# Performance work log

Measured on AMD Instinct MI355X. Metric: run time of the kernel, lower is better.

Reference implementation:

```python
"""Hybrid decoder trunk: DEPTH layers, each with parallel head groups (Hymba-style).

Each layer: RMSNorm -> one combined input projection whose columns are split into
  group A: 16-head LongNet-style dilated sliding-window attention, (window, dilation)
           branches (128,1), (512,4), (2048,16), keys gathered by stride, branches
           merged per position by their softmax denominators;
  group B: 16-query / 2-kv-head sliding-window (128) grouped-query attention with
           learned per-head attention sinks, computed in banded 128-blocks;
both with causal ALiBi penalties; per-group output RMSNorm, concatenation, one output
projection, residual add; then RMSNorm -> SwiGLU FFN -> residual add. Final RMSNorm.

Inputs: x (BATCH, SEQ, D_MODEL) float32 plus stacked per-layer weights.
Output: (BATCH, SEQ, D_MODEL).
"""
import jax, jax.numpy as jnp
from jax import lax

D_MODEL = 2048
BATCH = 4
SEQ = 2048
DEPTH = 4

HEAD_DIM = 64
N_HEADS_A = 16
N_HEADS_B = 16
N_KV_B = 2
REP_B = N_HEADS_B // N_KV_B
D_A = N_HEADS_A * HEAD_DIM
D_B = N_HEADS_B * HEAD_DIM
D_KV_B = N_KV_B * HEAD_DIM
D_MIX = D_A + D_B
IN_COLS = 3 * D_A + D_B + 2 * D_KV_B
N_ALIBI = N_HEADS_A + N_HEADS_B
DILATED_CFG = ((128, 1), (512, 4), (2048, 16))
SWA_WINDOW = 128
BLK = 128
D_FF = -(-(8 * D_MODEL) // (3 * 256)) * 256
EPS = 1e-6


def rmsnorm(x, g):
    xf = x.astype(jnp.float32)
    y = xf * lax.rsqrt(jnp.mean(xf * xf, axis=-1, keepdims=True) + EPS)
    return (y * g.astype(jnp.float32)).astype(x.dtype)


def alibi_slopes():
    idx = jnp.arange(N_ALIBI, dtype=jnp.float32)
    s = jnp.exp2(-8.0 * (idx + 1.0) / N_ALIBI)
    return s[0::2], s[1::2]


def banded_parts(q, k, v, slopes, max_dist, pos_scale):
    """Causal banded attention over a (sub)sequence, keys at sub-distance 0..max_dist.
    q: (N, G, R, L, Dh); k, v: (N, G, L, Dh); slopes: (G, R).
    Returns unnormalised numerator (N,G,R,L,Dh), row max and denominator (N,G,R,L,1)."""
    n, g, r, L, dh = q.shape
    nb = -(-L // BLK)
    pad = nb * BLK - L
    q = jnp.pad(q, ((0, 0), (0, 0), (0, 0), (0, pad), (0, 0)))
    k = jnp.pad(k, ((0, 0), (0, 0), (BLK, pad), (0, 0)))
    v = jnp.pad(v, ((0, 0), (0, 0), (BLK, pad), (0, 0)))
    qb = q.reshape(n, g, r, nb, BLK, dh)
    kb = k.reshape(n, g, nb + 1, BLK, dh)
    vb = v.reshape(n, g, nb + 1, BLK, dh)
    kw = jnp.concatenate([kb[:, :, :-1], kb[:, :, 1:]], axis=3)
    vw = jnp.concatenate([vb[:, :, :-1], vb[:, :, 1:]], axis=3)
    scores = jnp.einsum('ngrbqd,ngbkd->ngrbqk', qb, kw).astype(jnp.float32) * (dh ** -0.5)
    qi = jnp.arange(BLK)[:, None]
    ki = jnp.arange(2 * BLK)[None, :]
    dist = qi + BLK - ki
    key_pos = jnp.arange(nb)[:, None, None] * BLK + ki[None] - BLK
    valid = (dist >= 0) & (dist <= max_dist) & (key_pos >= 0)
    bias = -slopes.astype(jnp.float32)[:, :, None, None, None] * (dist * pos_scale).astype(jnp.float32)
    logits = jnp.where(valid, scores + bias, -jnp.inf)
    m = jnp.max(logits, axis=-1, keepdims=True)
    p = jnp.exp(logits - m)
    s = jnp.sum(p, axis=-1, keepdims=True)
    num = jnp.einsum('ngrbqk,ngbkd->ngrbqd', p, vw.astype(jnp.float32))
    num = num.reshape(n, g, r, nb * BLK, dh)[:, :, :, :L]
    m = m.reshape(n, g, r, nb * BLK, 1)[:, :, :, :L]
    s = s.reshape(n, g, r, nb * BLK, 1)[:, :, :, :L]
    return num, m, s


def dilated_attention(q, k, v, slopes):
    """q, k, v: (B, H, S, Dh); slopes: (H,). Returns (B, H, S, Dh) float32."""
    b, h, s_len, dh = q.shape
    nums, ms, ss = [], [], []
    for window, d in DILATED_CFG:
        ls = s_len // d

        def to_sub(t):
            return t.reshape(b, h, ls, d, dh).transpose(3, 0, 1, 2, 4).reshape(d * b, h, ls, dh)

        def from_sub(t):
            c = t.shape[-1]
            return t[:, :, 0].reshape(d, b, h, ls, c).transpose(1, 2, 3, 0, 4).reshape(b, h, s_len, c)

        num, m, sm = banded_parts(to_sub(q)[:, :, None], to_sub(k), to_sub(v),
                                  slopes[:, None], window // d, d)
        nums.append(from_sub(num))
        ms.append(from_sub(m))
        ss.append(from_sub(sm))
    m_all = jnp.maximum(jnp.maximum(ms[0], ms[1]), ms[2])
    w = [jnp.exp(mi - m_all) for mi in ms]
    numer = nums[0] * w[0] + nums[1] * w[1] + nums[2] * w[2]
    denom = ss[0] * w[0] + ss[1] * w[1] + ss[2] * w[2]
    return numer / denom


def swa_sink_attention(q, k, v, slopes, sinks):
    """q: (B, KV, R, S, Dh); k, v: (B, KV, S, Dh); slopes, sinks: (KV, R)."""
    num, m, s = banded_parts(q, k, v, slopes, SWA_WINDOW - 1, 1)
    sink = sinks.astype(jnp.float32)[None, :, :, None, None]
    m2 = jnp.maximum(m, sink)
    c = jnp.exp(m - m2)
    return (num * c) / (s * c + jnp.exp(sink - m2))


def setup_inputs(seed: int = 0) -> dict:
    key = jax.random.key(seed)
    ks = jax.random.split(key, 12)
    f32 = jnp.float32
    x = jax.random.normal(ks[0], (BATCH, SEQ, D_MODEL), f32)
    attn_norm = 1.0 + 0.05 * jax.random.normal(ks[1], (DEPTH, D_MODEL), f32)
    w_in = jax.random.normal(ks[2], (DEPTH, D_MODEL, IN_COLS), f32) * D_MODEL ** -0.5
    sinks = 0.5 * jax.random.normal(ks[3], (DEPTH, N_HEADS_B), f32)
    out_norm_a = 1.0 + 0.05 * jax.random.normal(ks[4], (DEPTH, D_A), f32)
    out_norm_b = 1.0 + 0.05 * jax.random.normal(ks[5], (DEPTH, D_B), f32)
    w_out = jax.random.normal(ks[6], (DEPTH, D_MIX, D_MODEL), f32) * D_MIX ** -0.5
    ffn_norm = 1.0 + 0.05 * jax.random.normal(ks[7], (DEPTH, D_MODEL), f32)
    w_gate = jax.random.normal(ks[8], (DEPTH, D_MODEL, D_FF), f32) * D_MODEL ** -0.5
    w_up = jax.random.normal(ks[9], (DEPTH, D_MODEL, D_FF), f32) * D_MODEL ** -0.5
    w_down = jax.random.normal(ks[10], (DEPTH, D_FF, D_MODEL), f32) * D_FF ** -0.5
    final_norm = 1.0 + 0.05 * jax.random.normal(ks[11], (D_MODEL,), f32)
    return {"x": x, "attn_norm": attn_norm, "w_in": w_in, "sinks": sinks,
            "out_norm_a": out_norm_a, "out_norm_b": out_norm_b, "w_out": w_out,
            "ffn_norm": ffn_norm, "w_gate": w_gate, "w_up": w_up, "w_down": w_down,
            "final_norm": final_norm}


def reference(x, attn_norm, w_in, sinks, out_norm_a, out_norm_b, w_out,
              ffn_norm, w_gate, w_up, w_down, final_norm):
    b, s_len, _ = x.shape
    slopes_a, slopes_b = alibi_slopes()
    slopes_b = slopes_b.reshape(N_KV_B, REP_B)
    for l in range(DEPTH):
        h = rmsnorm(x, attn_norm[l])
        proj = jnp.einsum('bsd,de->bse', h, w_in[l])
        c0, c1, c2 = D_A, 2 * D_A, 3 * D_A
        c3, c4 = c2 + D_B, c2 + D_B + D_KV_B
        qa = proj[..., :c0].reshape(b, s_len, N_HEADS_A, HEAD_DIM).transpose(0, 2, 1, 3)
        ka = proj[..., c0:c1].reshape(b, s_len, N_HEADS_A, HEAD_DIM).transpose(0, 2, 1, 3)
        va = proj[..., c1:c2].reshape(b, s_len, N_HEADS_A, HEAD_DIM).transpose(0, 2, 1, 3)
        qb = proj[..., c2:c3].reshape(b, s_len, N_KV_B, REP_B, HEAD_DIM).transpose(0, 2, 3, 1, 4)
        kb = proj[..., c3:c4].reshape(b, s_len, N_KV_B, HEAD_DIM).transpose(0, 2, 1, 3)
        vb = proj[..., c4:].reshape(b, s_len, N_KV_B, HEAD_DIM).transpose(0, 2, 1, 3)

        out_a = dilated_attention(qa, ka, va, slopes_a)
        out_a = out_a.transpose(0, 2, 1, 3).reshape(b, s_len, D_A).astype(x.dtype)
        out_b = swa_sink_attention(qb, kb, vb, slopes_b, sinks[l].reshape(N_KV_B, REP_B))
        out_b = out_b.transpose(0, 3, 1, 2, 4).reshape(b, s_len, D_B).astype(x.dtype)
        mix = jnp.concatenate([rmsnorm(out_a, out_norm_a[l]),
                               rmsnorm(out_b, out_norm_b[l])], axis=-1)
        x = x + jnp.einsum('bse,ed->bsd', mix, w_out[l])
        h = rmsnorm(x, ffn_norm[l])
        gate = jnp.einsum('bsd,df->bsf', h, w_gate[l])
        up = jnp.einsum('bsd,df->bsf', h, w_up[l])
        x = x + jnp.einsum('bsf,fd->bsd', jax.nn.silu(gate) * up, w_down[l])
    return rmsnorm(x, final_norm)
```

## Files before the change

kernel.hip:

```cpp
#include <hip/hip_runtime.h>
#include <hip/hip_cooperative_groups.h>
#include <cstdio>
#include <cstdint>
namespace cg = cooperative_groups;
namespace pg8 {
#define PG8_LAS __attribute__((address_space(3)))
typedef unsigned short bf16_t;
typedef short bf16x8 __attribute__((ext_vector_type(8)));
typedef float f32x4 __attribute__((ext_vector_type(4)));
typedef unsigned u32x4 __attribute__((ext_vector_type(4)));
constexpr int BM = 256, BK = 64, HALF = 128, HTB = HALF * BK * 2  , STAGE_BYTES = 8 * HTB, NXCD = 8, WGM = 8;

__host__ __device__ __forceinline__ int lds_byte(int r, int c) { const int st = (r >> 4) * 2 + (c >> 5), rr = r & 15, cc = c & 31, ob = rr * 64 + cc * 2; return st * 1024 + (ob ^ (((ob >> 9) & 1) << 5)); }
__host__ __device__ __forceinline__ void stage_rc(int b, int& R, int& C) { const int st = b / 1024, sb = b % 1024, swz = sb ^ (((sb >> 9) & 1) << 5); R = (st >> 1) * 16 + swz / 64; C = (st & 1) * 32 + (swz % 64) / 2; }
__host__ __device__ __forceinline__ int perm32(int rho) { const int n = rho >> 4, i = rho & 15; return 8 * (i >> 2) + 4 * n + (i & 3); }

struct Unit { int pm, pn; };
struct Gemm { const bf16_t* A; const bf16_t* Bt; int M, N, K; };

struct StaticOrder {
    int nM, nN, nwg, G, c;
    __host__ __device__ void init(int M, int N, int G_, int c_) { nM = M / BM; nN = N / BM; nwg = nM * nN; G = G_; c = c_; }
    __host__ __device__ bool next(int i, Unit& u) const {
        const long L = (long)i * G + c; if (L >= nwg) return false;
        int wgid = (int)L; { const int q = nwg / NXCD, r = nwg % NXCD, xcd = wgid % NXCD, off = wgid / NXCD; wgid = (xcd < r ? xcd * (q + 1) : r * (q + 1) + (xcd - r) * q) + off; }
        const int nig = WGM * nN, gid = wgid / nig, fm = gid * WGM, gsz = (nM - fm) < WGM ? (nM - fm) : WGM;
        u.pm = fm + ((wgid % nig) % gsz); u.pn = (wgid % nig) / gsz; return true;
    }
    __device__ __forceinline__ void a_ready(const Unit&) const {}
    __device__ __forceinline__ void done(const Unit&) const {}
};

__device__ __forceinline__ unsigned cvt_pk_bf16(float lo, float hi) { unsigned r; asm volatile("v_cvt_pk_bf16_f32 %0, %1, %2" : "=v"(r) : "v"(lo), "v"(hi)); return r; }
typedef float f32x2 __attribute__((ext_vector_type(2)));
template <class Epi, class Sched, bool ALIGN_EPI = false, bool SP2 = false>
__device__ __forceinline__ void gemm_phase(PG8_LAS unsigned char* lds, const Gemm g, const Sched& S, const Epi& E) {
    int tid_l = threadIdx.x; asm volatile("" : "+v"(tid_l));
    const int tid = tid_l, wid = __builtin_amdgcn_readfirstlane(tid >> 6), lane = tid & 63, wr = wid >> 2, wc = wid & 3, fr = lane & 15, fq = lane >> 4;
    const int K = g.K, nt = K / BK;
    unsigned voffA[2], voffB[2];
#pragma unroll
    for (int i = 0; i < 2; ++i) { int R, C; stage_rc(tid * 16 + i * 8192, R, C); const int Rb = Epi::PERM ? ((R & ~31) + perm32(R & 31)) : R;
        voffA[i] = (unsigned)(R * K + C) * 2u; voffB[i] = (unsigned)(Rb * K + C) * 2u; }
    const size_t kstep = (size_t)(BK * 2);
    const size_t hstep = (size_t)HALF * K * 2;
    const size_t tstep = 2 * hstep;
    const unsigned ldsw = (unsigned)wid * 1024u;
    const int aoff = lds_byte(wr * 64 + fr, fq * 8), boff = lds_byte(wc * 32 + fr, fq * 8);
#define PG8_SA(b, h) (((b) * 2 + (h)) * HTB)
#define PG8_SB(b, h) ((4 + (b) * 2 + (h)) * HTB)
#define PG8_STAGE(bufoff, gbase, voff) do { _Pragma("unroll") for (int _i = 0; _i < 2; ++_i) \
        __builtin_amdgcn_global_load_lds((const unsigned*)((const char*)(gbase) + (voff)[_i]), (PG8_LAS unsigned*)(lds + (bufoff) + ldsw + _i * 8192), 16, 0, 0); } while (0)
#define PG8_LDA(dst, b, h) do { _Pragma("unroll") for (int m = 0; m < 4; ++m) _Pragma("unroll") for (int k = 0; k < 2; ++k) dst[m][k] = *(const PG8_LAS bf16x8*)(lds + PG8_SA(b, h) + aoff + m * 2048 + k * 1024); } while (0)
#define PG8_LDB(dst, b, h) do { _Pragma("unroll") for (int n = 0; n < 2; ++n) _Pragma("unroll") for (int k = 0; k < 2; ++k) dst[n][k] = *(const PG8_LAS bf16x8*)(lds + PG8_SB(b, h) + boff + n * 2048 + k * 1024); } while (0)
#define PG8_MMA(ai, bj, At, Bt) do { __builtin_amdgcn_s_setprio(1); _Pragma("unroll") for (int m = 0; m < 4; ++m) _Pragma("unroll") for (int n = 0; n < 2; ++n) _Pragma("unroll") for (int k = 0; k < 2; ++k) \
        acc[ai][bj][m][n] = __builtin_amdgcn_mfma_f32_16x16x32_bf16(Bt[n][k], At[m][k], acc[ai][bj][m][n], 0, 0, 0); __builtin_amdgcn_s_setprio(0); } while (0)
#define PG8_WAIT_V(n) asm volatile("s_waitcnt vmcnt(" #n ")" ::: "memory")
#define PG8_WAIT_L(n) asm volatile("s_waitcnt lgkmcnt(" #n ")" ::: "memory")
#define PG8_BAR __builtin_amdgcn_s_barrier()
#define PG8_SCHED __builtin_amdgcn_sched_barrier(0)
    Unit cur, nxt; int ui = 0;
    if (!S.next(0, cur)) return;
    f32x4 acc[2][2][4][2];
#pragma unroll
    for (int a = 0; a < 2; ++a)
#pragma unroll
        for (int b = 0; b < 2; ++b)
#pragma unroll
            for (int m = 0; m < 4; ++m)
#pragma unroll
                for (int n = 0; n < 2; ++n) acc[a][b][m][n] = (f32x4){0.f, 0.f, 0.f, 0.f};
    bf16x8 At[4][2], B0[2][2], B1[2][2];
    const char* cA = (const char*)g.A + (size_t)cur.pm * tstep; const char* cB = (const char*)g.Bt + (size_t)cur.pn * tstep;
    S.a_ready(cur);
    if constexpr (SP2) {
        PG8_STAGE(PG8_SB(0, 0), cB, voffB); PG8_STAGE(PG8_SB(0, 1), cB + hstep, voffB); PG8_STAGE(PG8_SA(0, 0), cA, voffA); PG8_STAGE(PG8_SA(0, 1), cA + hstep, voffA);
        if (wr == 1) PG8_BAR;
        PG8_WAIT_V(2); PG8_BAR;
        PG8_STAGE(PG8_SB(1, 0), cB + kstep, voffB); PG8_STAGE(PG8_SA(1, 0), cA + kstep, voffA); PG8_STAGE(PG8_SB(1, 1), cB + hstep + kstep, voffB);
        PG8_WAIT_V(6); PG8_BAR;
    } else {
        PG8_STAGE(PG8_SB(0, 0), cB, voffB); PG8_STAGE(PG8_SA(0, 0), cA, voffA); PG8_STAGE(PG8_SB(0, 1), cB + hstep, voffB); PG8_STAGE(PG8_SA(0, 1), cA + hstep, voffA);
        if (wr == 1) PG8_BAR;
        PG8_WAIT_V(4); PG8_BAR;
        PG8_STAGE(PG8_SB(1, 0), cB + kstep, voffB); PG8_STAGE(PG8_SA(1, 0), cA + kstep, voffA); PG8_STAGE(PG8_SB(1, 1), cB + hstep + kstep, voffB);
        PG8_WAIT_V(6); PG8_BAR;
    }
    for (;;) {
        const bool has_next = S.next(ui + 1, nxt);
        const char* nA = has_next ? (const char*)g.A + (size_t)nxt.pm * tstep : cA; const char* nB = has_next ? (const char*)g.Bt + (size_t)nxt.pn * tstep : cB;
        for (int t = 0; t < nt; t += 2) {
            const bool last = (t == nt - 2);
            const char* a1 = cA + (size_t)(t + 1) * kstep;
            const char* a2 = last ? nA : cA + (size_t)(t + 2) * kstep; const char* b2 = last ? nB : cB + (size_t)(t + 2) * kstep;
            const char* a3 = a2 + kstep; const char* b3 = b2 + kstep;
            if (last && has_next) S.a_ready(nxt);
            if constexpr (SP2) {
            PG8_LDB(B0, 0, 0); PG8_LDB(B1, 0, 1); PG8_SCHED; PG8_LDA(At, 0, 0); PG8_STAGE(PG8_SA(1, 1), a1 + hstep, voffA);
            PG8_WAIT_V(8); PG8_WAIT_L(0); PG8_BAR; PG8_MMA(0, 0, At, B0); PG8_MMA(0, 1, At, B1); PG8_BAR; PG8_SCHED;
            PG8_LDA(At, 0, 1); PG8_STAGE(PG8_SB(0, 0), b2, voffB); PG8_STAGE(PG8_SB(0, 1), b2 + hstep, voffB); PG8_STAGE(PG8_SA(0, 0), a2, voffA);
            PG8_WAIT_V(8); PG8_WAIT_L(0); PG8_BAR; PG8_MMA(1, 0, At, B0); PG8_MMA(1, 1, At, B1); PG8_BAR; PG8_SCHED;
            PG8_LDB(B0, 1, 0); PG8_LDB(B1, 1, 1); PG8_SCHED; PG8_LDA(At, 1, 0); PG8_STAGE(PG8_SA(0, 1), a2 + hstep, voffA);
            PG8_WAIT_V(8); PG8_WAIT_L(0); PG8_BAR; PG8_MMA(0, 0, At, B0); PG8_MMA(0, 1, At, B1); PG8_BAR; PG8_SCHED;
            PG8_LDA(At, 1, 1); PG8_STAGE(PG8_SB(1, 0), b3, voffB); PG8_STAGE(PG8_SB(1, 1), b3 + hstep, voffB); PG8_STAGE(PG8_SA(1, 0), a3, voffA);
            PG8_WAIT_V(8); PG8_WAIT_L(0); PG8_BAR; PG8_MMA(1, 0, At, B0); PG8_MMA(1, 1, At, B1); PG8_BAR; PG8_SCHED;
            } else {
            PG8_LDB(B0, 0, 0); PG8_SCHED; PG8_LDA(At, 0, 0); PG8_STAGE(PG8_SA(1, 1), a1 + hstep, voffA);
            PG8_WAIT_L(8); PG8_BAR; PG8_WAIT_L(0); PG8_MMA(0, 0, At, B0); PG8_BAR; PG8_SCHED;
            PG8_LDB(B1, 0, 1); PG8_STAGE(PG8_SB(0, 0), b2, voffB);
            PG8_BAR; PG8_WAIT_L(0); PG8_MMA(0, 1, At, B1); PG8_BAR;
            PG8_LDA(At, 0, 1); PG8_STAGE(PG8_SA(0, 0), a2, voffA);
            PG8_BAR; PG8_WAIT_L(0); PG8_MMA(1, 0, At, B0); PG8_BAR; PG8_SCHED;
            PG8_STAGE(PG8_SB(0, 1), b2 + hstep, voffB);
            PG8_WAIT_V(6); PG8_BAR; PG8_MMA(1, 1, At, B1); PG8_BAR;
            PG8_LDB(B0, 1, 0); PG8_SCHED; PG8_LDA(At, 1, 0); PG8_STAGE(PG8_SA(0, 1), a2 + hstep, voffA);
            PG8_WAIT_L(8); PG8_BAR; PG8_WAIT_L(0); PG8_MMA(0, 0, At, B0); PG8_BAR; PG8_SCHED;
            PG8_LDB(B1, 1, 1); PG8_STAGE(PG8_SB(1, 0), b3, voffB);
            PG8_BAR; PG8_WAIT_L(0); PG8_MMA(0, 1, At, B1); PG8_BAR;
            PG8_LDA(At, 1, 1); PG8_STAGE(PG8_SA(1, 0), a3, voffA);
            PG8_BAR; PG8_WAIT_L(0); PG8_MMA(1, 0, At, B0); PG8_BAR; PG8_SCHED;
            PG8_STAGE(PG8_SB(1, 1), b3 + hstep, voffB);
            PG8_WAIT_V(6); PG8_BAR; PG8_MMA(1, 1, At, B1); PG8_BAR;
            }
        }
        if constexpr (ALIGN_EPI) { if (wr == 0) PG8_BAR; }
        if constexpr (!Epi::AFTER_DRAIN) { E(acc, cur, wr, wc, fr, fq); S.done(cur); }
        if (!has_next) break;
#pragma unroll
        for (int a = 0; a < 2; ++a)
#pragma unroll
            for (int b = 0; b < 2; ++b)
#pragma unroll
                for (int m = 0; m < 4; ++m)
#pragma unroll
                    for (int n = 0; n < 2; ++n) acc[a][b][m][n] = (f32x4){0.f, 0.f, 0.f, 0.f};
        cur = nxt; cA = nA; cB = nB; ++ui;
        if constexpr (ALIGN_EPI) { if (wr == 1) PG8_BAR; }
    }
    PG8_WAIT_V(0);
    if constexpr (!ALIGN_EPI) { if (wr == 0) PG8_BAR; }
    PG8_BAR;
    if constexpr (Epi::AFTER_DRAIN) { E.fused(acc, cur, wr, wc, fr, fq, lds, wid, lane); S.done(cur); }
#undef PG8_SA
#undef PG8_SB
#undef PG8_STAGE
#undef PG8_LDA
#undef PG8_LDB
#undef PG8_MMA
#undef PG8_WAIT_V
#undef PG8_WAIT_L
#undef PG8_BAR
#undef PG8_SCHED
}
}

#define LAS __attribute__((address_space(3)))
typedef unsigned short bf16;
typedef unsigned v4u __attribute__((ext_vector_type(4)));
typedef unsigned v2u __attribute__((ext_vector_type(2)));
typedef float f32x4 __attribute__((ext_vector_type(4)));
typedef short bf16x8 __attribute__((ext_vector_type(8)));
typedef short v4i16_t __attribute__((ext_vector_type(4)));

constexpr int BATCH = 4, SEQ = 2048, DM = 2048, DEPTH = 4;
constexpr int T = BATCH * SEQ;
constexpr int IN_COLS = 4352, DFF = 5632, NGU = 2 * DFF;
constexpr int C_QA = 0, C_KA = 1024, C_VA = 2048, C_QB = 3072, C_KB = 4096, C_VB = 4224;
constexpr float EPS = 1e-6f, LOG2E = 1.4426950408889634f;
constexpr int NWAVES = 8, NTHREADS = 512;
constexpr int LDS_BYTES = 136 * 1024;

constexpr size_t SZ_WIN = (size_t)IN_COLS * DM * 2, SZ_WOUT = (size_t)DM * DM * 2, SZ_WGU = (size_t)NGU * DM * 2, SZ_WDN = (size_t)DM * DFF * 2;
constexpr size_t WS_WIN = 0;
constexpr size_t WS_WOUT = WS_WIN + DEPTH * SZ_WIN;
constexpr size_t WS_WGU = WS_WOUT + DEPTH * SZ_WOUT;
constexpr size_t WS_WDN = WS_WGU + DEPTH * SZ_WGU;
constexpr size_t WS_XB = WS_WDN + DEPTH * SZ_WDN;
constexpr size_t WS_PROJ = WS_XB + (size_t)T * DM * 2;
constexpr size_t WS_OA = WS_PROJ + (size_t)T * IN_COLS * 2;
constexpr size_t WS_OB = WS_OA + 3 * (size_t)T * 1024 * 2;
constexpr size_t WS_MIX = WS_OB + (size_t)T * 1024 * 2;
constexpr size_t WS_ACT = WS_MIX + (size_t)T * DM * 2;
constexpr size_t WS_SSQ = WS_ACT + (size_t)T * DFF * 2;
constexpr size_t WS_MA = WS_SSQ + (size_t)T * 32 * 4;
constexpr size_t WS_LA = WS_MA + 3 * (size_t)T * 16 * 4;
constexpr size_t WS_END = WS_LA + 3 * (size_t)T * 16 * 4;

#define LDS_WAIT() asm volatile("s_waitcnt lgkmcnt(0)" ::: "memory")
__device__ __forceinline__ unsigned pkbf(float lo, float hi) { return pg8::cvt_pk_bf16(lo, hi); }
__device__ __forceinline__ float wave_sum(float v) {
#pragma unroll
    for (int o = 1; o < 64; o <<= 1) v += __shfl_xor(v, o);
    return v;
}
__device__ __forceinline__ float dot4(f32x4 v) { return (v[0] * v[0] + v[1] * v[1]) + (v[2] * v[2] + v[3] * v[3]); }

__device__ __forceinline__ float row_rstd(const float* ssq, int row, int fq) {
    const f32x4 a = *(const f32x4*)(ssq + (size_t)row * 32 + 8 * fq), b = *(const f32x4*)(ssq + (size_t)row * 32 + 8 * fq + 4);
    float s = ((a[0] + a[1]) + (a[2] + a[3])) + ((b[0] + b[1]) + (b[2] + b[3]));
    s += __shfl_xor(s, 16); s += __shfl_xor(s, 32);
    return __builtin_amdgcn_rsqf(s * (1.0f / DM) + EPS);
}
struct EpiScaleBf16 {
    static constexpr bool PERM = true, AFTER_DRAIN = false;
    bf16* O; int ldc; const float* ssq;
    __device__ __forceinline__ void operator()(const pg8::f32x4 (&acc)[2][2][4][2], const pg8::Unit& u, int wr, int wc, int fr, int fq) const {
        const int row0 = u.pm * 256 + wr * 64 + fr, col0 = u.pn * 256 + wc * 32 + 8 * fq;
#pragma unroll
        for (int ai = 0; ai < 2; ++ai)
#pragma unroll
            for (int m = 0; m < 4; ++m) {
                const int row = row0 + ai * 128 + m * 16; const float rs = row_rstd(ssq, row, fq); bf16* rowp = O + (size_t)row * ldc + col0;
#pragma unroll
                for (int bj = 0; bj < 2; ++bj) { const f32x4 v0 = acc[ai][bj][m][0] * rs, v1 = acc[ai][bj][m][1] * rs;
                    v4u w; w.x = pkbf(v0[0], v0[1]); w.y = pkbf(v0[2], v0[3]); w.z = pkbf(v1[0], v1[1]); w.w = pkbf(v1[2], v1[3]);
                    *(v4u*)(rowp + bj * 128) = w; }
            }
    }
};
struct EpiSwiglu {
    static constexpr bool PERM = true, AFTER_DRAIN = false;
    bf16* O; const float* ssq;
    __device__ __forceinline__ void operator()(const pg8::f32x4 (&acc)[2][2][4][2], const pg8::Unit& u, int wr, int wc, int fr, int fq) const {
        const int row0 = u.pm * 256 + wr * 64 + fr, col0 = u.pn * 128 + wc * 32 + 8 * fq;
#pragma unroll
        for (int ai = 0; ai < 2; ++ai)
#pragma unroll
            for (int m = 0; m < 4; ++m) {
                const int row = row0 + ai * 128 + m * 16; const float rs = row_rstd(ssq, row, fq);
                float a[8];
#pragma unroll
                for (int n = 0; n < 2; ++n)
#pragma unroll
                    for (int k = 0; k < 4; ++k) { const float g = acc[ai][0][m][n][k] * rs, up = acc[ai][1][m][n][k] * rs;
                        a[n * 4 + k] = g * __builtin_amdgcn_rcpf(1.0f + __builtin_amdgcn_exp2f(-g * LOG2E)) * up; }
                v4u w; w.x = pkbf(a[0], a[1]); w.y = pkbf(a[2], a[3]); w.z = pkbf(a[4], a[5]); w.w = pkbf(a[6], a[7]);
                *(v4u*)(O + (size_t)row * DFF + col0) = w;
            }
    }
};
struct EpiResid {
    static constexpr bool PERM = false, AFTER_DRAIN = false;
    float* x; bf16* xb; float* ssq;
    __device__ __forceinline__ void operator()(const pg8::f32x4 (&acc)[2][2][4][2], const pg8::Unit& u, int wr, int wc, int fr, int fq) const {
        const int row0 = u.pm * 256 + wr * 64 + fr, col0 = u.pn * 256 + wc * 32 + 4 * fq;
#pragma unroll
        for (int ai = 0; ai < 2; ++ai)
#pragma unroll
            for (int m = 0; m < 4; ++m) {
                const int row = row0 + ai * 128 + m * 16; float* xr = x + (size_t)row * DM + col0; bf16* br = xb + (size_t)row * DM + col0; float ss = 0.f;
#pragma unroll
                for (int bj = 0; bj < 2; ++bj)
#pragma unroll
                    for (int n = 0; n < 2; ++n) { const int off = bj * 128 + n * 16; const f32x4 v = *(const f32x4*)(xr + off) + acc[ai][bj][m][n];
                        *(f32x4*)(xr + off) = v; v2u w; w.x = pkbf(v[0], v[1]); w.y = pkbf(v[2], v[3]); *(v2u*)(br + off) = w; ss += dot4(v); }
                ss += __shfl_xor(ss, 16); ss += __shfl_xor(ss, 32);
                if (fq == 0) ssq[(size_t)row * 32 + u.pn * 4 + wc] = ss;
            }
    }
};

__device__ __forceinline__ void p0_item(const float* __restrict__ W, int K, int N, bf16* WT, const float* g, int mode, LAS float* scr, int item, int lane) {
    const int nblk = N >> 6, kb = item / nblk, nb = item - kb * nblk, k0 = kb << 6, n0 = nb << 6;
    f32x4 v[16];
    const float* src = W + (size_t)(k0 + (lane >> 4)) * N + n0 + 4 * (lane & 15);
#pragma unroll
    for (int i = 0; i < 16; ++i) v[i] = *(const f32x4*)(src + (size_t)(4 * i) * N);
#pragma unroll
    for (int i = 0; i < 16; ++i) { LAS float* d = scr + (4 * i + (lane >> 4)) * 65 + 4 * (lane & 15); d[0] = v[i][0]; d[1] = v[i][1]; d[2] = v[i][2]; d[3] = v[i][3]; }
    LDS_WAIT();
    const int c = lane & 7;
    f32x4 g0 = {1.f, 1.f, 1.f, 1.f}, g1 = {1.f, 1.f, 1.f, 1.f};
    if (g) { g0 = *(const f32x4*)(g + k0 + 8 * c); g1 = *(const f32x4*)(g + k0 + 8 * c + 4); }
#pragma unroll
    for (int j = 0; j < 8; ++j) {
        const int n = (lane >> 3) + 8 * j; const LAS float* s = scr + (8 * c) * 65 + n;
        v4u o; o.x = pkbf(s[0] * g0[0], s[65] * g0[1]); o.y = pkbf(s[130] * g0[2], s[195] * g0[3]); o.z = pkbf(s[260] * g1[0], s[325] * g1[1]); o.w = pkbf(s[390] * g1[2], s[455] * g1[3]);
        const int nn = n0 + n; const int row = (mode == 0) ? nn : (((nn >> 7) << 8) + (nn & 127) + (mode == 2 ? 128 : 0));
        *(v4u*)(WT + (size_t)row * K + k0 + 8 * c) = o;
    }
    LDS_WAIT();
}

struct Args {
    const float* x; const float* attn_norm; const float* w_in; const float* sinks; const float* out_norm_a; const float* out_norm_b;
    const float* w_out; const float* ffn_norm; const float* w_gate; const float* w_up; const float* w_down; const float* final_norm;
    float* out; unsigned char* ws; int ph_lo, ph_hi;
};

__device__ __forceinline__ void p0_phase(const Args& a, LAS unsigned char* lds, int wave, int lane) {
    LAS float* scr = (LAS float*)(lds + wave * 16640);
    const int gw = blockIdx.x * NWAVES + wave, NGW = gridDim.x * NWAVES;
    constexpr int I_IN = (DM / 64) * (IN_COLS / 64), I_OUT = (DM / 64) * (DM / 64), I_G = (DM / 64) * (DFF / 64), I_D = (DFF / 64) * (DM / 64);
    constexpr int I_LAYER = I_IN + I_OUT + 2 * I_G + I_D;
    for (int it = gw; it < DEPTH * I_LAYER; it += NGW) {
        const int l = it / I_LAYER; int r = it - l * I_LAYER;
        if (r < I_IN) { p0_item(a.w_in + (size_t)l * DM * IN_COLS, DM, IN_COLS, (bf16*)(a.ws + WS_WIN + l * SZ_WIN), a.attn_norm + l * DM, 0, scr, r, lane); continue; } r -= I_IN;
        if (r < I_OUT) { p0_item(a.w_out + (size_t)l * DM * DM, DM, DM, (bf16*)(a.ws + WS_WOUT + l * SZ_WOUT), nullptr, 0, scr, r, lane); continue; } r -= I_OUT;
        if (r < I_G) { p0_item(a.w_gate + (size_t)l * DM * DFF, DM, DFF, (bf16*)(a.ws + WS_WGU + l * SZ_WGU), a.ffn_norm + l * DM, 1, scr, r, lane); continue; } r -= I_G;
        if (r < I_G) { p0_item(a.w_up + (size_t)l * DM * DFF, DM, DFF, (bf16*)(a.ws + WS_WGU + l * SZ_WGU), a.ffn_norm + l * DM, 2, scr, r, lane); continue; } r -= I_G;
        p0_item(a.w_down + (size_t)l * DFF * DM, DFF, DM, (bf16*)(a.ws + WS_WDN + l * SZ_WDN), nullptr, 0, scr, r, lane);
    }
    bf16* xb = (bf16*)(a.ws + WS_XB); float* ssq = (float*)(a.ws + WS_SSQ);
    for (int m = gw; m < T; m += NGW) {
        const f32x4* xr = (const f32x4*)(a.x + (size_t)m * DM) + lane; f32x4 v[8]; float ss = 0.f;
#pragma unroll
        for (int j = 0; j < 8; ++j) { v[j] = xr[64 * j]; ss += dot4(v[j]); }
        ss = wave_sum(ss);
        f32x4* orow = (f32x4*)(a.out + (size_t)m * DM) + lane; v2u* brow = (v2u*)(xb + (size_t)m * DM) + lane;
#pragma unroll
        for (int j = 0; j < 8; ++j) { orow[64 * j] = v[j]; v2u w; w.x = pkbf(v[j][0], v[j][1]); w.y = pkbf(v[j][2], v[j][3]); brow[64 * j] = w; }
        if (lane < 32) ssq[(size_t)m * 32 + lane] = (lane == 0) ? ss : 0.f;
    }
}

constexpr int KV_PITCH = 144, KV_ROWS = 272, LDS_KOFF = 0, LDS_VOFF = KV_ROWS * KV_PITCH;
constexpr int N_UNITS_A = 3 * 1024, N_UNITS = N_UNITS_A + 1024;
__device__ __forceinline__ v4i16_t vtr(const LAS unsigned char* p) { return __builtin_amdgcn_ds_read_tr16_b64_v4i16((LAS v4i16_t*)p); }

__device__ __forceinline__ void attn_unit(LAS unsigned char* lds, const bf16* __restrict__ proj, int idx, const float* sinks_l,
                                          bf16* oA, bf16* oB, float* mA, float* lA, int tid, int wave, int lane) {
    int d, b, r, qt, qcol, kcol, vcol, br, hh; float slope, maxd, sink_l2 = 0.f;
    if (idx < N_UNITS_A) {
        br = idx >> 10; const int rem = idx & 1023; d = (br == 0) ? 1 : (br == 1 ? 4 : 16);
        b = rem >> 8; hh = (rem >> 4) & 15; const int nqt = 16 / d, w16 = rem & 15; r = w16 / nqt; qt = w16 - r * nqt;
        qcol = C_QA + hh * 64; kcol = C_KA + hh * 64; vcol = C_VA + hh * 64;
        slope = __builtin_amdgcn_exp2f(-(float)(2 * hh + 1) * 0.25f); maxd = 128.f;
    } else {
        br = 3; const int rem = idx - N_UNITS_A; d = 1; r = 0;
        b = rem >> 8; const int g = (rem >> 7) & 1, rr = (rem >> 4) & 7; qt = rem & 15; hh = g * 8 + rr;
        qcol = C_QB + hh * 64; kcol = C_KB + g * 64; vcol = C_VB + g * 64;
        slope = __builtin_amdgcn_exp2f(-(float)(hh + 1) * 0.5f); maxd = 127.f;
        sink_l2 = sinks_l[hh] * LOG2E;
    }
    const float sl2 = slope * (float)d * LOG2E;
    const float C2 = 0.125f * LOG2E;
    const int fr = lane & 15, fq = lane >> 4;
    {
        const int c8 = tid & 7, r0 = tid >> 3;
#pragma unroll
        for (int i = 0; i < 4; ++i) {
            const int row = r0 + 64 * i, ks = 128 * qt - 128 + row;
            v4u kv = {0u, 0u, 0u, 0u}, vv = {0u, 0u, 0u, 0u};
            if (ks >= 0) { const bf16* p = proj + (size_t)(b * SEQ + r + d * ks) * IN_COLS + 8 * c8; kv = *(const v4u*)(p + kcol); vv = *(const v4u*)(p + vcol); }
            *(LAS v4u*)(lds + LDS_KOFF + row * KV_PITCH + 16 * c8) = kv;
            *(LAS v4u*)(lds + LDS_VOFF + row * KV_PITCH + 16 * c8) = vv;
        }
        if (tid < 128) { const int row = 256 + (tid >> 3); const v4u z = {0u, 0u, 0u, 0u};
            *(LAS v4u*)(lds + LDS_KOFF + row * KV_PITCH + 16 * c8) = z; *(LAS v4u*)(lds + LDS_VOFF + row * KV_PITCH + 16 * c8) = z; }
    }
    const int iq = 128 * qt + 16 * wave + fr;
    const size_t grow = (size_t)(b * SEQ + r + d * iq);
    const bf16* qp = proj + grow * IN_COLS + qcol + 8 * fq;
    const bf16x8 q0 = *(const bf16x8*)qp, q1 = *(const bf16x8*)(qp + 32);
    __syncthreads();
    f32x4 sc[9];
    {
        const LAS unsigned char* kb = lds + LDS_KOFF + (16 * wave + fr) * KV_PITCH + 16 * fq;
#pragma unroll
        for (int j = 0; j < 9; ++j) {
            const bf16x8 k0 = *(const LAS bf16x8*)(kb + j * 16 * KV_PITCH), k1 = *(const LAS bf16x8*)(kb + j * 16 * KV_PITCH + 64);
            f32x4 z = {0.f, 0.f, 0.f, 0.f};
            z = __builtin_amdgcn_mfma_f32_16x16x32_bf16(k0, q0, z, 0, 0, 0);
            sc[j] = __builtin_amdgcn_mfma_f32_16x16x32_bf16(k1, q1, z, 0, 0, 0);
        }
    }
    const float bl = (float)(fr - 4 * fq);
    const bool early = (qt == 0);
    float mx = -INFINITY;
#pragma unroll
    for (int j = 0; j < 9; ++j)
#pragma unroll
        for (int jj = 0; jj < 4; ++jj) {
            const float dist = (float)(128 - 16 * j - jj) + bl;
            float v = __builtin_fmaf(sc[j][jj], C2, -sl2 * dist);
            bool ok = true;
            if (j == 0) ok = dist <= maxd;
            if (j == 8) ok = dist >= 0.f;
            if (early && (wave + j < 8)) ok = false;
            v = ok ? v : -INFINITY; sc[j][jj] = v; mx = __builtin_fmaxf(mx, v);
        }
    mx = __builtin_fmaxf(mx, __shfl_xor(mx, 16)); mx = __builtin_fmaxf(mx, __shfl_xor(mx, 32));
    float lsum = 0.f;
#pragma unroll
    for (int j = 0; j < 9; ++j)
#pragma unroll
        for (int jj = 0; jj < 4; ++jj) { const float p = __builtin_amdgcn_exp2f(sc[j][jj] - mx); sc[j][jj] = p; lsum += p; }
    lsum += __shfl_xor(lsum, 16); lsum += __shfl_xor(lsum, 32);
    f32x4 o[4];
#pragma unroll
    for (int dt = 0; dt < 4; ++dt) o[dt] = (f32x4){0.f, 0.f, 0.f, 0.f};
    {
        const int q4 = (lane & 15) >> 2, p4 = lane & 3;
        const LAS unsigned char* vb = lds + LDS_VOFF + (16 * wave + 4 * fq + q4) * KV_PITCH + 8 * p4;
#pragma unroll
        for (int c = 0; c < 5; ++c) {
            v4u yw; yw.x = pkbf(sc[2 * c][0], sc[2 * c][1]); yw.y = pkbf(sc[2 * c][2], sc[2 * c][3]);
            if (c < 4) { yw.z = pkbf(sc[(c < 4) ? 2 * c + 1 : 0][0], sc[(c < 4) ? 2 * c + 1 : 0][1]); yw.w = pkbf(sc[(c < 4) ? 2 * c + 1 : 0][2], sc[(c < 4) ? 2 * c + 1 : 0][3]); }
            else { yw.z = 0u; yw.w = 0u; }
            const bf16x8 Y = __builtin_bit_cast(bf16x8, yw);
#pragma unroll
            for (int dt = 0; dt < 4; ++dt) {
                const v4i16_t lo = vtr(vb + (32 * c) * KV_PITCH + 32 * dt), hi = vtr(vb + (32 * c + 16) * KV_PITCH + 32 * dt);
                const bf16x8 X = {lo[0], lo[1], lo[2], lo[3], hi[0], hi[1], hi[2], hi[3]};
                o[dt] = __builtin_amdgcn_mfma_f32_16x16x32_bf16(X, Y, o[dt], 0, 0, 0);
            }
        }
    }
    float inv; bf16* op;
    if (br < 3) {
        inv = __builtin_amdgcn_rcpf(lsum);
        if (fq == 0) { mA[((size_t)br * T + grow) * 16 + hh] = mx; lA[((size_t)br * T + grow) * 16 + hh] = lsum; }
        op = oA + ((size_t)br * T + grow) * 1024 + hh * 64 + 4 * fq;
    } else {
        const float m2 = __builtin_fmaxf(mx, sink_l2), cf = __builtin_amdgcn_exp2f(mx - m2);
        inv = cf * __builtin_amdgcn_rcpf(lsum * cf + __builtin_amdgcn_exp2f(sink_l2 - m2));
        op = oB + grow * 1024 + hh * 64 + 4 * fq;
    }
#pragma unroll
    for (int dt = 0; dt < 4; ++dt) { v2u w; w.x = pkbf(o[dt][0] * inv, o[dt][1] * inv); w.y = pkbf(o[dt][2] * inv, o[dt][3] * inv); *(v2u*)(op + 16 * dt) = w; }
    __syncthreads();
}

__device__ __forceinline__ void merge_phase(const Args& a, int layer, int wave, int lane) {
    const bf16* oA = (const bf16*)(a.ws + WS_OA); const bf16* oB = (const bf16*)(a.ws + WS_OB);
    const float* mA = (const float*)(a.ws + WS_MA); const float* lA = (const float*)(a.ws + WS_LA);
    bf16* mix = (bf16*)(a.ws + WS_MIX);
    const float* gA = a.out_norm_a + layer * 1024 + lane * 16; const float* gB = a.out_norm_b + layer * 1024 + lane * 16;
    const int gw = blockIdx.x * NWAVES + wave, NGW = gridDim.x * NWAVES, ha = lane >> 2;
    for (int t = gw; t < T; t += NGW) {
        float wgt[3]; float mxx = -INFINITY;
#pragma unroll
        for (int i = 0; i < 3; ++i) { wgt[i] = mA[((size_t)i * T + t) * 16 + ha]; mxx = __builtin_fmaxf(mxx, wgt[i]); }
        float wsum = 0.f;
#pragma unroll
        for (int i = 0; i < 3; ++i) { wgt[i] = __builtin_amdgcn_exp2f(wgt[i] - mxx) * lA[((size_t)i * T + t) * 16 + ha]; wsum += wgt[i]; }
        const float winv = 1.0f / wsum;
        float acc[16];
#pragma unroll
        for (int k = 0; k < 16; ++k) acc[k] = 0.f;
#pragma unroll
        for (int i = 0; i < 3; ++i) {
            const v4u* p = (const v4u*)(oA + ((size_t)i * T + t) * 1024 + lane * 16); const float wi = wgt[i] * winv;
#pragma unroll
            for (int h2 = 0; h2 < 2; ++h2) { const v4u q = p[h2];
#pragma unroll
                for (int k = 0; k < 4; ++k) { acc[h2 * 8 + 2 * k] += wi * __uint_as_float(q[k] << 16); acc[h2 * 8 + 2 * k + 1] += wi * __uint_as_float(q[k] & 0xffff0000u); } }
        }
        float ss = 0.f;
#pragma unroll
        for (int k = 0; k < 16; ++k) ss += acc[k] * acc[k];
        ss = wave_sum(ss);
        float rs = __builtin_amdgcn_rsqf(ss * (1.0f / 1024.f) + EPS);
        {
            v4u o0, o1; const f32x4 g0 = *(const f32x4*)(gA), g1 = *(const f32x4*)(gA + 4), g2 = *(const f32x4*)(gA + 8), g3 = *(const f32x4*)(gA + 12);
            o0.x = pkbf(acc[0] * rs * g0[0], acc[1] * rs * g0[1]); o0.y = pkbf(acc[2] * rs * g0[2], acc[3] * rs * g0[3]);
            o0.z = pkbf(acc[4] * rs * g1[0], acc[5] * rs * g1[1]); o0.w = pkbf(acc[6] * rs * g1[2], acc[7] * rs * g1[3]);
            o1.x = pkbf(acc[8] * rs * g2[0], acc[9] * rs * g2[1]); o1.y = pkbf(acc[10] * rs * g2[2], acc[11] * rs * g2[3]);
            o1.z = pkbf(acc[12] * rs * g3[0], acc[13] * rs * g3[1]); o1.w = pkbf(acc[14] * rs * g3[2], acc[15] * rs * g3[3]);
            v4u* mp = (v4u*)(mix + (size_t)t * DM + lane * 16); mp[0] = o0; mp[1] = o1;
        }
        {
            const v4u* p = (const v4u*)(oB + (size_t)t * 1024 + lane * 16);
#pragma unroll
            for (int h2 = 0; h2 < 2; ++h2) { const v4u q = p[h2];
#pragma unroll
                for (int k = 0; k < 4; ++k) { acc[h2 * 8 + 2 * k] = __uint_as_float(q[k] << 16); acc[h2 * 8 + 2 * k + 1] = __uint_as_float(q[k] & 0xffff0000u); } }
            ss = 0.f;
#pragma unroll
            for (int k = 0; k < 16; ++k) ss += acc[k] * acc[k];
            ss = wave_sum(ss);
            rs = __builtin_amdgcn_rsqf(ss * (1.0f / 1024.f) + EPS);
            v4u o0, o1; const f32x4 g0 = *(const f32x4*)(gB), g1 = *(const f32x4*)(gB + 4), g2 = *(const f32x4*)(gB + 8), g3 = *(const f32x4*)(gB + 12);
            o0.x = pkbf(acc[0] * rs * g0[0], acc[1] * rs * g0[1]); o0.y = pkbf(acc[2] * rs * g0[2], acc[3] * rs * g0[3]);
            o0.z = pkbf(acc[4] * rs * g1[0], acc[5] * rs * g1[1]); o0.w = pkbf(acc[6] * rs * g1[2], acc[7] * rs * g1[3]);
            o1.x = pkbf(acc[8] * rs * g2[0], acc[9] * rs * g2[1]); o1.y = pkbf(acc[10] * rs * g2[2], acc[11] * rs * g2[3]);
            o1.z = pkbf(acc[12] * rs * g3[0], acc[13] * rs * g3[1]); o1.w = pkbf(acc[14] * rs * g3[2], acc[15] * rs * g3[3]);
            v4u* mp = (v4u*)(mix + (size_t)t * DM + 1024 + lane * 16); mp[0] = o0; mp[1] = o1;
        }
    }
}

__device__ __forceinline__ void final_phase(const Args& a, int wave, int lane) {
    const int gw = blockIdx.x * NWAVES + wave, NGW = gridDim.x * NWAVES;
    for (int m = gw; m < T; m += NGW) {
        f32x4* xr = (f32x4*)(a.out + (size_t)m * DM) + lane; const f32x4* gr = (const f32x4*)a.final_norm + lane; f32x4 v[8]; float ss = 0.f;
#pragma unroll
        for (int j = 0; j < 8; ++j) { v[j] = xr[64 * j]; ss += dot4(v[j]); }
        ss = wave_sum(ss);
        const float rs = __builtin_amdgcn_rsqf(ss * (1.0f / DM) + EPS);
#pragma unroll
        for (int j = 0; j < 8; ++j) xr[64 * j] = v[j] * rs * gr[64 * j];
    }
}

constexpr int N_PHASES = 2 + 6 * DEPTH;
__global__ void __launch_bounds__(NTHREADS, 2) fwd_megakernel(Args a) {
    extern __shared__ __attribute__((aligned(16))) unsigned char lds_raw[];
    cg::grid_group grid = cg::this_grid();
    LAS unsigned char* lds = (LAS unsigned char*)lds_raw;
    bf16* xb = (bf16*)(a.ws + WS_XB); bf16* proj = (bf16*)(a.ws + WS_PROJ); bf16* mix = (bf16*)(a.ws + WS_MIX); bf16* act = (bf16*)(a.ws + WS_ACT);
    float* ssq = (float*)(a.ws + WS_SSQ);
    for (int ph = a.ph_lo; ph < a.ph_hi; ++ph) {
        int tid_l = threadIdx.x; asm volatile("" : "+v"(tid_l));
        const int tid = tid_l, lane = tid & 63, wave = __builtin_amdgcn_readfirstlane(tid >> 6);
        if (ph == 0) p0_phase(a, lds, wave, lane);
        else if (ph == N_PHASES - 1) final_phase(a, wave, lane);
        else {
            const int l = (ph - 1) / 6, k = (ph - 1) - 6 * l;
            if (k == 0) {
                pg8::Gemm g{xb, (const bf16*)(a.ws + WS_WIN + l * SZ_WIN), T, IN_COLS, DM}; pg8::StaticOrder S; S.init(T, IN_COLS, (int)gridDim.x, (int)blockIdx.x);
                EpiScaleBf16 E{proj, IN_COLS, ssq};
                pg8::gemm_phase<EpiScaleBf16, pg8::StaticOrder, true, true>(lds, g, S, E);
            } else if (k == 1) {
                for (int idx = blockIdx.x; idx < N_UNITS; idx += gridDim.x)
                    attn_unit(lds, proj, idx, a.sinks + l * 16, (bf16*)(a.ws + WS_OA), (bf16*)(a.ws + WS_OB), (float*)(a.ws + WS_MA), (float*)(a.ws + WS_LA), tid, wave, lane);
            } else if (k == 2) {
                merge_phase(a, l, wave, lane);
            } else if (k == 3) {
                pg8::Gemm g{mix, (const bf16*)(a.ws + WS_WOUT + l * SZ_WOUT), T, DM, DM}; pg8::StaticOrder S; S.init(T, DM, (int)gridDim.x, (int)blockIdx.x);
                EpiResid E{a.out, xb, ssq};
                pg8::gemm_phase<EpiResid, pg8::StaticOrder, false, true>(lds, g, S, E);
            } else if (k == 4) {
                pg8::Gemm g{xb, (const bf16*)(a.ws + WS_WGU + l * SZ_WGU), T, NGU, DM}; pg8::StaticOrder S; S.init(T, NGU, (int)gridDim.x, (int)blockIdx.x);
                EpiSwiglu E{act, ssq};
                pg8::gemm_phase<EpiSwiglu, pg8::StaticOrder, true, true>(lds, g, S, E);
            } else {
                pg8::Gemm g{act, (const bf16*)(a.ws + WS_WDN + l * SZ_WDN), T, DM, DFF}; pg8::StaticOrder S; S.init(T, DM, (int)gridDim.x, (int)blockIdx.x);
                EpiResid E{a.out, xb, ssq};
                pg8::gemm_phase<EpiResid, pg8::StaticOrder, false, true>(lds, g, S, E);
            }
        }
        if (ph + 1 < a.ph_hi) grid.sync();
    }
}

extern "C" void kernel_launch(void* const* d_in, const int* in_sizes, int n_in, void* d_out, int out_size, void* d_ws, size_t ws_size, hipStream_t stream) {
    static int grid = 0;
    if (grid == 0) {
        if (n_in != 12 || in_sizes[0] != T * DM || out_size != T * DM || ws_size < WS_END) { fprintf(stderr, "kernel_launch: unexpected shapes (n_in %d, out %d, ws %zu < %zu)\n", n_in, out_size, ws_size, (size_t)WS_END); grid = -1; return; }
        int dev = 0, cus = 0, per_cu = 0;
        if (hipGetDevice(&dev) != hipSuccess || hipDeviceGetAttribute(&cus, hipDeviceAttributeMultiprocessorCount, dev) != hipSuccess) { grid = -1; return; }
        if (hipFuncSetAttribute((const void*)fwd_megakernel, hipFuncAttributeMaxDynamicSharedMemorySize, LDS_BYTES) != hipSuccess) { fprintf(stderr, "kernel_launch: hipFuncSetAttribute failed\n"); grid = -1; return; }
        if (hipOccupancyMaxActiveBlocksPerMultiprocessor(&per_cu, (const void*)fwd_megakernel, NTHREADS, LDS_BYTES) != hipSuccess || per_cu < 1) per_cu = 1;
        (void)hipGetLastError();
        grid = cus * per_cu;
    }
    if (grid < 0) return;
    Args a{};
    a.x = (const float*)d_in[0]; a.attn_norm = (const float*)d_in[1]; a.w_in = (const float*)d_in[2]; a.sinks = (const float*)d_in[3];
    a.out_norm_a = (const float*)d_in[4]; a.out_norm_b = (const float*)d_in[5]; a.w_out = (const float*)d_in[6]; a.ffn_norm = (const float*)d_in[7];
    a.w_gate = (const float*)d_in[8]; a.w_up = (const float*)d_in[9]; a.w_down = (const float*)d_in[10]; a.final_norm = (const float*)d_in[11];
    a.out = (float*)d_out; a.ws = (unsigned char*)d_ws; a.ph_lo = 0; a.ph_hi = N_PHASES;
    void* args[] = {&a};
    const hipError_t e = hipLaunchCooperativeKernel((const void*)fwd_megakernel, dim3(grid), dim3(NTHREADS), args, LDS_BYTES, stream);
    if (e != hipSuccess) fprintf(stderr, "kernel_launch: cooperative launch failed: %s (grid %d)\n", hipGetErrorString(e), grid);
}
```

Baseline: 4.252 ms.

## Replace cooperative grid.sync with hierarchical per-XCD atomic barrier

Adds a two-level software grid barrier. Blocks first arrive on a per-XCD counter, then one representative per XCD arrives on a top-level counter, and generation words release the waiters. It replaces cg grid.sync for every phase boundary after the first, aiming to cut the cost of cross-die atomics at the 25 barriers. It also adds a memset of the barrier words before each launch, timeout and spin-cap escape paths, and PROBE macros for phase duplication that are off by default. The risks are subtle memory-ordering bugs and an extra memset launch per call.

```diff
diff --git a/kernel.hip b/kernel.hip
--- a/kernel.hip
+++ b/kernel.hip
@@ -184,7 +184,10 @@
 constexpr size_t WS_SSQ = WS_ACT + (size_t)T * DFF * 2;
 constexpr size_t WS_MA = WS_SSQ + (size_t)T * 32 * 4;
 constexpr size_t WS_LA = WS_MA + 3 * (size_t)T * 16 * 4;
-constexpr size_t WS_END = WS_LA + 3 * (size_t)T * 16 * 4;
+constexpr size_t WS_BAR = WS_LA + 3 * (size_t)T * 16 * 4;
+constexpr size_t BAR_BYTES = 16384;
+constexpr size_t WS_END = WS_BAR + BAR_BYTES;
+constexpr int MISC_OFF = 135168;
 
 #define LDS_WAIT() asm volatile("s_waitcnt lgkmcnt(0)" ::: "memory")
 __device__ __forceinline__ unsigned pkbf(float lo, float hi) { return pg8::cvt_pk_bf16(lo, hi); }
@@ -494,20 +497,101 @@
     }
 }
 
-constexpr int N_PHASES = 2 + 6 * DEPTH;
+
+#define RLX_AGENT __ATOMIC_RELAXED, __HIP_MEMORY_SCOPE_AGENT
+#define XB_TMO      128
+#define XB_XCNT(j)  (256  + 64 * (j))
+#define XB_XSUB(j)  (1280 + 64 * (j))
+#define XB_XGEN(j)  (2304 + 64 * (j))
+#define XB_TOP      3328
+#define XB_TOPGEN   3392
+#define XCD_BAR_WORDS 3456
+#define XB_SPIN_CAP (1u << 18)
+
+__device__ __forceinline__ unsigned xb_ld(unsigned* p)              { return __hip_atomic_load(p, __ATOMIC_RELAXED, __HIP_MEMORY_SCOPE_AGENT); }
+__device__ __forceinline__ unsigned xb_add(unsigned* p, unsigned v) { return __hip_atomic_fetch_add(p, v, __ATOMIC_RELAXED, __HIP_MEMORY_SCOPE_AGENT); }
+__device__ __forceinline__ unsigned xb_xcc_id() { return (unsigned)__builtin_amdgcn_s_getreg((3 << 11) | 20) & 0xFu; }
+#define XB_SPIN(cond, bar) do { unsigned _sp = 0; while (cond) { __builtin_amdgcn_s_sleep(1); \
+    if ((++_sp & 255u) == 0u) { if (xb_ld(&(bar)[XB_TMO])) break; if (_sp > XB_SPIN_CAP) { atomicAdd(&(bar)[XB_TMO], 1u); break; } } } } while (0)
+
+struct XcdBarrier {
+    unsigned* bar; unsigned x;
+    volatile LAS unsigned* st;
+};
+
+__device__ __forceinline__ XcdBarrier xcd_barrier_post(unsigned* bar, volatile LAS unsigned* st) {
+    XcdBarrier b; b.bar = bar; b.x = xb_xcc_id(); b.st = st;
+    if (threadIdx.x == 0) (void)xb_add(&bar[XB_XCNT(b.x)], 1u);
+    return b;
+}
+__device__ __forceinline__ void xcd_barrier_complete(unsigned* bar, unsigned x, unsigned& nloc, unsigned& nx) {
+    const unsigned G = gridDim.x * gridDim.y * gridDim.z;
+    unsigned sum, cnt, mine, sp = 0u;
+    for (;;) {
+        sum = 0u; cnt = 0u; mine = 0u;
+#pragma unroll
+        for (unsigned j = 0; j < 16; ++j) { const unsigned c = xb_ld(&bar[XB_XCNT(j)]); sum += c; cnt += (c > 0u) ? 1u : 0u; mine = (j == x) ? c : mine; }
+        if (sum == G) break;
+        __builtin_amdgcn_s_sleep(1);
+        if ((++sp & 255u) == 0u) { if (xb_ld(&bar[XB_TMO])) break; if (sp > XB_SPIN_CAP) { atomicAdd(&bar[XB_TMO], 1u); break; } }
+    }
+    nloc = mine > 0u ? mine : 1u; nx = cnt > 0u ? cnt : 1u;
+}
+
+__device__ __forceinline__ void xcd_barrier(const XcdBarrier& b) {
+    asm volatile("s_waitcnt vmcnt(0)" ::: "memory");
+    __syncthreads();
+    if (threadIdx.x == 0) {
+        unsigned* bar = b.bar;
+        __builtin_amdgcn_s_waitcnt(0);
+        unsigned nloc = b.st[0], nx = b.st[1];
+        if (nloc == 0u) { xcd_barrier_complete(bar, b.x, nloc, nx); b.st[0] = nloc; b.st[1] = nx; }
+        const unsigned old = xb_add(&bar[XB_XSUB(b.x)], 1u);
+        const unsigned gen = old / nloc;
+        if (old + 1u == (gen + 1u) * nloc) {
+            __builtin_amdgcn_fence(__ATOMIC_RELEASE, "agent");
+            asm volatile("s_waitcnt vmcnt(0)" ::: "memory");
+            const unsigned og = xb_add(&bar[XB_TOP], 1u);
+            const unsigned tg = og / nx;
+            if (og + 1u == (tg + 1u) * nx) xb_add(&bar[XB_TOPGEN], 1u);
+            else XB_SPIN(xb_ld(&bar[XB_TOPGEN]) == tg, bar);
+            __builtin_amdgcn_fence(__ATOMIC_ACQUIRE, "agent");
+            xb_add(&bar[XB_XGEN(b.x)], 1u);
+            asm volatile("s_waitcnt vmcnt(0)" ::: "memory");
+        } else {
+            XB_SPIN(xb_ld(&bar[XB_XGEN(b.x)]) == gen, bar);
+            __builtin_amdgcn_fence(__ATOMIC_ACQUIRE, "agent");
+            asm volatile("s_waitcnt vmcnt(0)" ::: "memory");
+        }
+    }
+    __syncthreads();
+}
+
+#ifndef PROBE_DUP
+#define PROBE_DUP -1
+#endif
+#ifndef PROBE_P0
+#define PROBE_P0 0
+#endif
+constexpr int PL = 6 + (PROBE_DUP >= 0 ? 1 : 0), PH0 = 1 + PROBE_P0;
+constexpr int N_PHASES = PH0 + 1 + PL * DEPTH;
 __global__ void __launch_bounds__(NTHREADS, 2) fwd_megakernel(Args a) {
     extern __shared__ __attribute__((aligned(16))) unsigned char lds_raw[];
     cg::grid_group grid = cg::this_grid();
     LAS unsigned char* lds = (LAS unsigned char*)lds_raw;
     bf16* xb = (bf16*)(a.ws + WS_XB); bf16* proj = (bf16*)(a.ws + WS_PROJ); bf16* mix = (bf16*)(a.ws + WS_MIX); bf16* act = (bf16*)(a.ws + WS_ACT);
     float* ssq = (float*)(a.ws + WS_SSQ);
+    volatile LAS unsigned* MISC = (volatile LAS unsigned*)(lds + MISC_OFF);
+    if (threadIdx.x < 32) MISC[threadIdx.x] = 0u;
+    __syncthreads();
+    XcdBarrier bar = xcd_barrier_post((unsigned*)(a.ws + WS_BAR), MISC + 8);
     for (int ph = a.ph_lo; ph < a.ph_hi; ++ph) {
         int tid_l = threadIdx.x; asm volatile("" : "+v"(tid_l));
         const int tid = tid_l, lane = tid & 63, wave = __builtin_amdgcn_readfirstlane(tid >> 6);
-        if (ph == 0) p0_phase(a, lds, wave, lane);
+        if (ph < PH0) p0_phase(a, lds, wave, lane);
         else if (ph == N_PHASES - 1) final_phase(a, wave, lane);
         else {
-            const int l = (ph - 1) / 6, k = (ph - 1) - 6 * l;
+            const int l = (ph - PH0) / PL, kq = (ph - PH0) - PL * l, k = (PROBE_DUP >= 0 && kq > PROBE_DUP) ? kq - 1 : kq;
             if (k == 0) {
                 pg8::Gemm g{xb, (const bf16*)(a.ws + WS_WIN + l * SZ_WIN), T, IN_COLS, DM}; pg8::StaticOrder S; S.init(T, IN_COLS, (int)gridDim.x, (int)blockIdx.x);
                 EpiScaleBf16 E{proj, IN_COLS, ssq};
@@ -531,7 +615,7 @@
                 pg8::gemm_phase<EpiResid, pg8::StaticOrder, false, true>(lds, g, S, E);
             }
         }
-        if (ph + 1 < a.ph_hi) grid.sync();
+        if (ph + 1 < a.ph_hi) { if (ph == 0) grid.sync(); else xcd_barrier(bar); }
     }
 }
 
@@ -547,6 +631,7 @@
         grid = cus * per_cu;
     }
     if (grid < 0) return;
+    if (hipMemsetAsync((unsigned char*)d_ws + WS_BAR, 0, BAR_BYTES, stream) != hipSuccess) { fprintf(stderr, "kernel_launch: memset of the barrier words failed\n"); return; }
     Args a{};
     a.x = (const float*)d_in[0]; a.attn_norm = (const float*)d_in[1]; a.w_in = (const float*)d_in[2]; a.sinks = (const float*)d_in[3];
     a.out_norm_a = (const float*)d_in[4]; a.out_norm_b = (const float*)d_in[5]; a.w_out = (const float*)d_in[6]; a.ffn_norm = (const float*)d_in[7];
```

Measured after the change: 3.720 ms. 1.14x faster.
